# Kernel optimization log

Hardware: AMD Instinct MI355X
Metric: run time of the kernel (lower is better)

Reference implementation:

```python
import math
import jax, jax.numpy as jnp
from jax import lax
import numpy as np

D_MODEL = 1024
BATCH = 8
SEQ = 2048
DEPTH = 1
DEC_BATCH = 16
DEC_SEQ = 64
PAST_LEN = 1024

CHUNK = 64
Q_BLOCK = 128
SB_HEADS = 8
SB_HEAD_DIM = 64
SB_WIDTH = SB_HEADS * SB_HEAD_DIM
ML_HEADS = 4
ML_HEAD_DIM = 128
ML_WIDTH = ML_HEADS * ML_HEAD_DIM
CONV_W = 4
D_FF = -(-8 * D_MODEL // (3 * 256)) * 256
EPS = 1e-6
IN_SPLITS = (SB_WIDTH, SB_WIDTH, SB_WIDTH,
             2 * ML_WIDTH,
             ML_WIDTH, ML_WIDTH,
             ML_HEADS, ML_HEADS,
             D_MODEL, D_MODEL)
IN_WIDTH = 3 * SB_WIDTH + 4 * ML_WIDTH + 2 * ML_HEADS + 2 * D_MODEL


def _rmsnorm(x, g):
    xf = x.astype(jnp.float32)
    y = xf * lax.rsqrt(jnp.mean(xf * xf, axis=-1, keepdims=True) + EPS) * g.astype(jnp.float32)
    return y.astype(x.dtype)


def _stick_breaking(q, k, v, q_start):
    B, L, H, dh = q.shape
    T = k.shape[1]
    blk = min(Q_BLOCK, L)
    nb = L // blk
    qb = jnp.moveaxis(q.reshape(B, nb, blk, H, dh), 1, 0)
    pos = (q_start + jnp.arange(L)).reshape(nb, blk)
    k_pos = jnp.arange(T)
    scale = 1.0 / math.sqrt(dh)

    def one_block(args):
        qi, pi = args
        z = jnp.einsum('bqhd,bkhd->bhqk', qi, k).astype(jnp.float32) * scale
        mask = k_pos[None, :] < pi[:, None]
        log_1mb = jnp.where(mask, jax.nn.log_sigmoid(-z), 0.0)
        tail = lax.cumsum(log_1mb, axis=3, reverse=True) - log_1mb
        a = jnp.where(mask, jnp.exp(jax.nn.log_sigmoid(z) + tail), 0.0)
        return jnp.einsum('bhqk,bkhd->bqhd', a.astype(v.dtype), v)

    out = lax.map(one_block, (qb, pos))
    return jnp.moveaxis(out, 0, 1).reshape(B, L, H * dh)


def _mlstm_chunk(carry, inp):
    C, n, m = carry
    q, k, v, log_i, log_f = inp
    L = q.shape[2]
    b = jnp.cumsum(log_f, axis=-1)
    tril = jnp.tril(jnp.ones((L, L), bool))
    d_log = b[..., :, None] - b[..., None, :] + log_i[..., None, :]
    d_log = jnp.where(tril, d_log, -jnp.inf)
    inter = b + m[..., None]
    m_t = jnp.maximum(inter, jnp.max(d_log, axis=-1))
    w_intra = jnp.exp(d_log - m_t[..., None])
    w_inter = jnp.exp(inter - m_t)
    s = jnp.einsum('bhtd,bhsd->bhts', q, k) * w_intra
    num = jnp.einsum('bhts,bhsd->bhtd', s, v) + w_inter[..., None] * jnp.einsum('bhvk,bhtk->bhtv', C, q)
    den = jnp.sum(s, axis=-1) + w_inter * jnp.einsum('bhk,bhtk->bht', n, q)
    h = num / jnp.maximum(jnp.abs(den), jnp.exp(-m_t))[..., None]
    b_last = b[..., -1]
    g = b_last[..., None] - b + log_i
    m_new = jnp.maximum(b_last + m, jnp.max(g, axis=-1))
    wg = jnp.exp(g - m_new[..., None])
    decay = jnp.exp(b_last + m - m_new)
    C_new = decay[..., None, None] * C + jnp.einsum('bhs,bhsv,bhsk->bhvk', wg, v, k)
    n_new = decay[..., None] * n + jnp.einsum('bhs,bhsk->bhk', wg, k)
    return (C_new, n_new, m_new), h


def _to_chunks(a, n_chunks, csz):
    B, H = a.shape[:2]
    a = a.reshape((B, H, n_chunks, csz) + a.shape[3:])
    return jnp.moveaxis(a, 2, 0)


def _mlstm(q, k, v, log_i, log_f, C0, n0, m0):
    B, L, H, d = q.shape
    f32 = jnp.float32
    qh, kh, vh = (jnp.swapaxes(a.astype(f32), 1, 2) for a in (q, k, v))
    li, lf = (jnp.swapaxes(a.astype(f32), 1, 2) for a in (log_i, log_f))
    csz = min(CHUNK, L)
    nc = L // csz
    xs = tuple(_to_chunks(a, nc, csz) for a in (qh, kh, vh, li, lf))
    carry0 = (C0.astype(f32), n0.astype(f32), m0.astype(f32))
    (C1, n1, m1), hs = lax.scan(_mlstm_chunk, carry0, xs)
    h = jnp.moveaxis(hs, 0, 2).reshape(B, H, L, d)
    return jnp.swapaxes(h, 1, 2), C1, n1, m1


def _layer(x, c, sb_k_past, sb_v_past, C0, n0, m0, conv0,
           norm1_g, norm2_g, w_ada, b_ada, w_in, b_if, w_conv, b_conv, ml_norm_g,
           w_a, w_b, w_out, w_ff_gate, w_ff_up, w_ff_down):
    B, L, _ = x.shape
    q_start = sb_k_past.shape[1]
    mod = jax.nn.silu(c) @ w_ada + b_ada
    sh1, sc1, g1, sh2, sc2, g2 = jnp.split(mod[:, None, :], 6, axis=-1)

    u = _rmsnorm(x, norm1_g) * (1 + sc1) + sh1
    proj = u @ w_in
    idx = np.cumsum(IN_SPLITS)[:-1]
    sq, sk, sv, mqk_pre, mv, mo, mi, mf, ga, gb = jnp.split(proj, idx, axis=-1)

    k_new = sk.reshape(B, L, SB_HEADS, SB_HEAD_DIM)
    v_new = sv.reshape(B, L, SB_HEADS, SB_HEAD_DIM)
    k_all = jnp.concatenate([sb_k_past.astype(k_new.dtype), k_new], axis=1)
    v_all = jnp.concatenate([sb_v_past.astype(v_new.dtype), v_new], axis=1)
    y_a = _stick_breaking(sq.reshape(B, L, SB_HEADS, SB_HEAD_DIM), k_all, v_all, q_start)

    xpad = jnp.concatenate([conv0.astype(mqk_pre.dtype), mqk_pre], axis=1)
    conv = b_conv + sum(xpad[:, j:j + L, :] * w_conv[j] for j in range(CONV_W))
    conv = jax.nn.silu(conv)
    conv_new = xpad[:, L:, :]
    mq, mk = jnp.split(conv, 2, axis=-1)
    mq = mq.reshape(B, L, ML_HEADS, ML_HEAD_DIM)
    mk = mk.reshape(B, L, ML_HEADS, ML_HEAD_DIM) * (1.0 / math.sqrt(ML_HEAD_DIM))
    mvh = mv.reshape(B, L, ML_HEADS, ML_HEAD_DIM)
    log_i = (mi + b_if[:ML_HEADS]).astype(jnp.float32)
    log_f = jax.nn.log_sigmoid((mf + b_if[ML_HEADS:]).astype(jnp.float32))
    h, C1, n1, m1 = _mlstm(mq, mk, mvh, log_i, log_f, C0, n0, m0)
    h = h * lax.rsqrt(jnp.mean(h * h, axis=-1, keepdims=True) + EPS)
    h = (h.reshape(B, L, ML_WIDTH) * ml_norm_g.astype(jnp.float32)).astype(x.dtype)
    y_b = jax.nn.sigmoid(mo) * h

    merged = jax.nn.sigmoid(ga) * (y_a @ w_a) + jax.nn.sigmoid(gb) * (y_b @ w_b)
    x = x + g1 * (merged @ w_out)

    u2 = _rmsnorm(x, norm2_g) * (1 + sc2) + sh2
    x = x + g2 * ((jax.nn.silu(u2 @ w_ff_gate) * (u2 @ w_ff_up)) @ w_ff_down)
    return x, (k_new, v_new, C1, n1, m1, conv_new)


def setup_inputs(seed: int = 0) -> dict:
    key = jax.random.key(seed)
    ks = iter(jax.random.split(key, 40))
    f32 = jnp.float32

    def nrm(shape, scale):
        return jax.random.normal(next(ks), shape, f32) * scale

    def gain(shape):
        return 1.0 + nrm(shape, 0.02)

    b_if = jnp.concatenate([nrm((DEPTH, ML_HEADS), 0.1),
                            jnp.linspace(3.0, 6.0, ML_HEADS, dtype=f32)[None, :] + nrm((DEPTH, ML_HEADS), 0.1)], axis=-1)
    return {
        'x_prompt': nrm((BATCH, SEQ, D_MODEL), 1.0),
        'x_sample': nrm((DEC_BATCH, DEC_SEQ, D_MODEL), 1.0),
        'c_prompt': nrm((BATCH, D_MODEL), 1.0),
        'c_sample': nrm((DEC_BATCH, D_MODEL), 1.0),
        'cache_sb_k': nrm((DEPTH, DEC_BATCH, PAST_LEN, SB_HEADS, SB_HEAD_DIM), 1.0),
        'cache_sb_v': nrm((DEPTH, DEC_BATCH, PAST_LEN, SB_HEADS, SB_HEAD_DIM), 1.0),
        'state_mlstm_C': nrm((DEPTH, DEC_BATCH, ML_HEADS, ML_HEAD_DIM, ML_HEAD_DIM), 0.3),
        'state_mlstm_n': nrm((DEPTH, DEC_BATCH, ML_HEADS, ML_HEAD_DIM), 0.3),
        'state_mlstm_m': nrm((DEPTH, DEC_BATCH, ML_HEADS), 1.0),
        'state_conv': nrm((DEPTH, DEC_BATCH, CONV_W - 1, 2 * ML_WIDTH), 1.0),
        'norm1_g': gain((DEPTH, D_MODEL)),
        'norm2_g': gain((DEPTH, D_MODEL)),
        'w_ada': nrm((DEPTH, D_MODEL, 6 * D_MODEL), 0.5 * D_MODEL ** -0.5),
        'b_ada': nrm((DEPTH, 6 * D_MODEL), 0.02),
        'w_in': nrm((DEPTH, D_MODEL, IN_WIDTH), D_MODEL ** -0.5),
        'b_if': b_if,
        'w_conv': nrm((DEPTH, CONV_W, 2 * ML_WIDTH), CONV_W ** -0.5),
        'b_conv': nrm((DEPTH, 2 * ML_WIDTH), 0.02),
        'ml_norm_g': gain((DEPTH, ML_WIDTH)),
        'w_a': nrm((DEPTH, SB_WIDTH, D_MODEL), SB_WIDTH ** -0.5),
        'w_b': nrm((DEPTH, ML_WIDTH, D_MODEL), ML_WIDTH ** -0.5),
        'w_out': nrm((DEPTH, D_MODEL, D_MODEL), D_MODEL ** -0.5),
        'w_ff_gate': nrm((DEPTH, D_MODEL, D_FF), D_MODEL ** -0.5),
        'w_ff_up': nrm((DEPTH, D_MODEL, D_FF), D_MODEL ** -0.5),
        'w_ff_down': nrm((DEPTH, D_FF, D_MODEL), D_FF ** -0.5),
        'final_g': gain((D_MODEL,)),
    }


def reference(x_prompt, x_sample, c_prompt, c_sample, cache_sb_k, cache_sb_v,
              state_mlstm_C, state_mlstm_n, state_mlstm_m, state_conv,
              norm1_g, norm2_g, w_ada, b_ada, w_in, b_if, w_conv, b_conv, ml_norm_g,
              w_a, w_b, w_out, w_ff_gate, w_ff_up, w_ff_down, final_g):
    f32 = jnp.float32
    bp = x_prompt.shape[0]
    hp, hs = x_prompt, x_sample
    p_states, s_states = [], []
    for l in range(DEPTH):
        params = (norm1_g[l], norm2_g[l], w_ada[l], b_ada[l], w_in[l], b_if[l], w_conv[l], b_conv[l],
                  ml_norm_g[l], w_a[l], w_b[l], w_out[l], w_ff_gate[l], w_ff_up[l], w_ff_down[l])
        empty_kv = jnp.zeros((bp, 0, SB_HEADS, SB_HEAD_DIM), x_prompt.dtype)
        hp, sp = _layer(hp, c_prompt, empty_kv, empty_kv,
                        jnp.zeros((bp, ML_HEADS, ML_HEAD_DIM, ML_HEAD_DIM), f32),
                        jnp.zeros((bp, ML_HEADS, ML_HEAD_DIM), f32),
                        jnp.zeros((bp, ML_HEADS), f32),
                        jnp.zeros((bp, CONV_W - 1, 2 * ML_WIDTH), x_prompt.dtype),
                        *params)
        hs, ss = _layer(hs, c_sample, cache_sb_k[l], cache_sb_v[l], state_mlstm_C[l],
                        state_mlstm_n[l], state_mlstm_m[l], state_conv[l], *params)
        p_states.append(sp)
        s_states.append(ss)
    y_prompt = _rmsnorm(hp, final_g)
    y_sample = _rmsnorm(hs, final_g)
    pk, pv, pC, pn, pm, pconv = (jnp.stack([st[i] for st in p_states]) for i in range(6))
    sk, sv, sC, sn, sm, sconv = (jnp.stack([st[i] for st in s_states]) for i in range(6))
    return (y_prompt, y_sample, pk, pv, pC, pn, pm, pconv, sk, sv, sC, sn, sm, sconv)
```

## Files before the change

### kernel.hip

```cpp
#include <hip/hip_runtime.h>
#include <hip/hip_cooperative_groups.h>
#include <stdint.h>
#include <stdio.h>
namespace cg = cooperative_groups;

#ifndef ONE_LAUNCH
#define ONE_LAUNCH 1
#endif

typedef unsigned short bf16_t;
using bf16x8 = __attribute__((ext_vector_type(8))) short;
using f32x4 = __attribute__((ext_vector_type(4))) float;

#define NTHREADS 512
#define LDS_BYTES 155648
constexpr int kNP = 16384;
constexpr int kT = 17408;
constexpr int kINW = 5640;

struct Params {
  const float *x_prompt, *x_sample, *c_prompt, *c_sample, *cache_k, *cache_v, *st_C, *st_n, *st_m, *st_conv;
  const float *norm1_g, *norm2_g, *w_ada, *b_ada, *w_in, *b_if, *w_conv, *b_conv, *ml_norm_g, *w_a, *w_b, *w_out,
      *w_gate, *w_up, *w_down, *final_g;
  float* out;
// ... 113 lines not shown
    const char* sb = sa + 32768;
    if (BATCH) {
      bf16x8 af[2][4], bfr[2][4];
#pragma unroll
      for (int ks = 0; ks < 2; ks++) {
        const int ch = ((ks * 4 + fq) ^ ((fr >> 1) & 7)) * 16;
#pragma unroll
        for (int m = 0; m < 4; m++) af[ks][m] = lds8(sa + (wr * 64 + m * 16 + fr) * 128 + ch);
#pragma unroll
        for (int n = 0; n < 4; n++) bfr[ks][n] = lds8(sb + (wc * 64 + n * 16 + fr) * 128 + ch);
      }
      __builtin_amdgcn_s_setprio(1);
#pragma unroll
      for (int ks = 0; ks < 2; ks++) {
#pragma unroll
        for (int m = 0; m < 4; m++)
#pragma unroll
          for (int n = 0; n < 4; n++) acc[m][n] = MFMA(af[ks][m], bfr[ks][n], acc[m][n]);
      }
      __builtin_amdgcn_s_setprio(0);
    } else {
#pragma unroll
      for (int ks = 0; ks < 2; ks++) {
        bf16x8 af[4], bfr[4];
        const int ch = ((ks * 4 + fq) ^ ((fr >> 1) & 7)) * 16;
#pragma unroll
        for (int m = 0; m < 4; m++) af[m] = lds8(sa + (wr * 64 + m * 16 + fr) * 128 + ch);
#pragma unroll
        for (int n = 0; n < 4; n++) bfr[n] = lds8(sb + (wc * 64 + n * 16 + fr) * 128 + ch);
#pragma unroll
        for (int m = 0; m < 4; m++)
#pragma unroll
          for (int n = 0; n < 4; n++) acc[m][n] = MFMA(af[m], bfr[n], acc[m][n]);
      }
    }
  }
}
__device__ __forceinline__ void tile_map(int tile, int MT, int NT, int& mt, int& nt) {
  int per = 8 * NT;
  int g = tile / per, r = tile - g * per;
  int gsz = min(8, MT - g * 8);
  mt = g * 8 + r % gsz;
  nt = r / gsz;
}
__device__ __forceinline__ void zero_acc(f32x4 (&acc)[4][4]) {
#pragma unroll
  for (int m = 0; m < 4; m++)
#pragma unroll
    for (int n = 0; n < 4; n++) acc[m][n] = (f32x4){0.f, 0.f, 0.f, 0.f};
}

__device__ __forceinline__ void transpose_quad(const float* __restrict__ src, int lds_, size_t sstep, bf16_t* __restrict__ dst, int ldd,
                               int k0, int kstep, int nbase, int nstep, int mode, char* smem) {
  float* tl = (float*)smem;
  const int tid = launder_tid();
  float4 v[4][2];
#pragma unroll
  for (int q = 0; q < 4; q++)
#pragma unroll
    for (int i = 0; i < 2; i++) {
      int idx = tid + i * 512;
      int k = idx >> 4, n4 = (idx & 15) * 4;
      v[q][i] = *(const float4*)(src + q * sstep + (size_t)k * lds_ + n4);
    }
  __syncthreads();
#pragma unroll
// ... 210 lines not shown
        for (int h = 0; h < 4; h++) {
          p.GI[row * 4 + h] = gv[h] + p.b_if[h];
          p.LF[row * 4 + h] = logsig(gv[4 + h] + p.b_if[4 + h]);
        }
      }
    }
  }
}
__device__ __forceinline__ void phase_b(const Params& p, char* smem) {
  const int NTASK = kT / 32;
  {
    float* swg = (float*)smem + 2048;
    for (int i = threadIdx.x; i < 8192; i += 512) swg[i] = p.w_in[(size_t)(i & 1023) * kINW + 3584 + (i >> 10)];
  }
  for (int task = blockIdx.x; task < NTASK + 288; task += gridDim.x) {
    if (task < NTASK) {
      norm_task(p, task, 0, smem);
    } else {
      int i = (task - NTASK) * 512 + threadIdx.x;
      int s = i / 6144, c = i - s * 6144;
      float a = p.b_ada[c];
#pragma unroll
      for (int ks = 0; ks < 8; ks++) a += p.modp[(size_t)(ks * 24 + s) * 6144 + c];
      p.modf[i] = a;
    }
  }
}
__device__ __forceinline__ void phase_g(const Params& p, char* smem) {
  for (int task = blockIdx.x; task < kT / 32; task += gridDim.x) norm_task(p, task, 1, smem);
}

__device__ __forceinline__ void gate_task(const Params& p, int seq, int h, char* smem);
__device__ __forceinline__ void phase_c(const Params& p, char* smem) {
  const int MT = 68, NT = 44;
  const int tid = launder_tid(), lane = tid & 63, w = tid >> 6, wr = w >> 1, wc = w & 1, fr = lane & 15, fq = lane >> 4;
  for (int item = blockIdx.x; item < 96; item += gridDim.x) {
    if (item < 32) gate_task(p, item >> 2, item & 3, smem);
    else gate_task(p, 8 + ((item - 32) >> 2), item & 3, smem);
  }
  int cur = 0;
  {
    int mt0, nt0;
    tile_map(blockIdx.x, MT, NT, mt0, nt0);
    gemm_prologue(p.U + (size_t)mt0 * 256 * 1024, 1024, p.Wt_in + (size_t)nt0 * 128 * 1024, 1024, smem, cur);
  }
  for (int tile = blockIdx.x; tile < MT * NT; tile += gridDim.x) {
    int mt, nt, nmt, nnt;
    tile_map(tile, MT, NT, mt, nt);
    const bool hn = tile + (int)gridDim.x < MT * NT;
    tile_map(hn ? tile + (int)gridDim.x : tile, MT, NT, nmt, nnt);
    f32x4 acc[4][4];
    zero_acc(acc);
    gemm_tile(p.U + (size_t)mt * 256 * 1024, 1024, p.Wt_in + (size_t)nt * 128 * 1024, 1024, 1024,
              p.U + (size_t)nmt * 256 * 1024, 1024, p.Wt_in + (size_t)nnt * 128 * 1024, 1024, hn, smem, acc, cur);
    const int rbase = mt * 256 + wr * 64;
    const int seq = seq_of(rbase);
    const bool isp = seq < 8;
    const int sb = seq - 8;
    const int srow0 = isp ? seq * 2048 : kNP + sb * 64;
    const int L = isp ? 2048 : 64;
    const int cbase = nt * 128 + wc * 64;
    const int tb = rbase - srow0;
#pragma unroll
    for (int m = 0; m < 4; m++) {
#pragma unroll
      for (int n = 0; n < 4; n++) {
        const int col = cbase + n * 16 + fr;
        const int t4 = tb + m * 16 + fq * 4;
        const int row4 = rbase + m * 16 + fq * 4;
        f32x4 v = acc[m][n];
        if (cbase < 512) {
#pragma unroll
          for (int r = 0; r < 4; r++) p.Qb[(size_t)(row4 + r) * 512 + col] = f2bf(v[r]);
        } else if (cbase < 1024) {
          const int c = col - 512, h = c >> 6, d = c & 63;
          float* o = isp ? p.out + O_KP + (size_t)row4 * 512 + c : p.out + O_KS + (size_t)(row4 - kNP) * 512 + c;
          bf16_t* kb = isp ? p.Kp + ((size_t)(seq * 8 + h) * 2048 + t4) * 64 + d
                           : p.Ks + ((size_t)(sb * 8 + h) * 1152 + 1024 + t4) * 64 + d;
#pragma unroll
          for (int r = 0; r < 4; r++) {
            o[r * 512] = v[r];
            kb[r * 64] = f2bf(v[r]);
          }
        } else if (cbase < 1536) {
          const int c = col - 1024, h = c >> 6, d = c & 63;
          float* o = isp ? p.out + O_VP + (size_t)row4 * 512 + c : p.out + O_VS + (size_t)(row4 - kNP) * 512 + c;
#pragma unroll
          for (int r = 0; r < 4; r++) o[r * 512] = v[r];
          bf16_t* vt = isp ? p.VTp + ((size_t)(seq * 8 + h) * 64 + d) * 2048 + t4
                           : p.VTs + ((size_t)(sb * 8 + h) * 64 + d) * 1152 + 1024 + t4;
          uint2 pk;
          pk.x = pack2(v[0], v[1]);
          pk.y = pack2(v[2], v[3]);
          *(uint2*)vt = pk;
        } else if (cbase < 2560) {
          const int c = col - 1536;
#pragma unroll
          for (int r = 0; r < 4; r++) {
            p.MQK[(size_t)(row4 + r) * 1024 + c] = f2bf(v[r]);
            int t = t4 + r;
            if (t >= L - 3) {
              float* o = isp ? p.out + O_CVP + (size_t)(seq * 3 + (t - (L - 3))) * 1024 + c
                             : p.out + O_CVS + (size_t)(sb * 3 + (t - (L - 3))) * 1024 + c;
              *o = v[r];
            }
          }
        } else if (cbase < 3072) {
          const int c = col - 2560, h = c >> 7, d = c & 127;
          bf16_t* vt = isp ? p.MVTp + ((size_t)(seq * 4 + h) * 128 + d) * 2048 + t4
                           : p.MVTs + ((size_t)(sb * 4 + h) * 128 + d) * 64 + t4;
          uint2 pk;
          pk.x = pack2(v[0], v[1]);
          pk.y = pack2(v[2], v[3]);
          *(uint2*)vt = pk;
        } else if (cbase < 3584) {
          const int c = col - 3072;
#pragma unroll
          for (int r = 0; r < 4; r++) p.SO[(size_t)(row4 + r) * 512 + c] = f2bf(sigm(v[r]));
        } else if (cbase < 4608) {
          const int c = col - 3584;
#pragma unroll
          for (int r = 0; r < 4; r++) p.GA[(size_t)(row4 + r) * 1024 + c] = f2bf(sigm(v[r]));
        } else {
          const int c = col - 4608;
#pragma unroll
          for (int r = 0; r < 4; r++) p.GB[(size_t)(row4 + r) * 1024 + c] = f2bf(sigm(v[r]));
        }
      }
    }
  }
}

__device__ __forceinline__ void lds_barrier() { asm volatile("s_waitcnt lgkmcnt(0)\n\ts_barrier" ::: "memory"); }
__device__ __forceinline__ void attn_task(const Params& p, int seq, int h, int qt, char* smem) {
  const int tid = launder_tid(), lane = tid & 63, w = tid >> 6, fr = lane & 15, fq = lane >> 4;
  const bool isp = seq < 8;
  const int sb = seq - 8;
  const int past = isp ? 0 : 1024;
  const int Tlen = isp ? 2048 : 1152;
  const int row0 = (isp ? seq * 2048 : kNP + sb * 64) + qt * 64;
  const int p0 = past + qt * 64;
  const bf16_t* Kb = isp ? p.Kp + (size_t)(seq * 8 + h) * 2048 * 64 : p.Ks + (size_t)(sb * 8 + h) * 1152 * 64;
  const bf16_t* VT = isp ? p.VTp + (size_t)(seq * 8 + h) * 64 * 2048 : p.VTs + (size_t)(sb * 8 + h) * 64 * 1152;
  bf16_t* sQ = (bf16_t*)smem;
  bf16_t* sK = sQ + 64 * 72;
  bf16_t* sVT = sK + 128 * 72;
  bf16_t* sP = sVT + 64 * 136;
  float* sZ = (float*)(sP + 64 * 136);
  int* sFlag = (int*)(sZ + 64 * 132);

  __syncthreads();
  {
    int r = tid >> 3, chn = tid & 7;
    uint4 q = *(const uint4*)(p.Qb + (size_t)(row0 + r) * 512 + h * 64 + chn * 8);
    *(uint4*)(sQ + r * 72 + chn * 8) = q;
  }
  const int kt_d = (p0 + 62) >> 7;
  const int ki0 = tid, ki1 = tid + 512;
  const bf16_t* kptr0 = Kb + (size_t)(ki0 >> 3) * 64 + (ki0 & 7) * 8;
  const bf16_t* kptr1 = Kb + (size_t)(ki1 >> 3) * 64 + (ki1 & 7) * 8;
  const bf16_t* vptr0 = VT + (size_t)(ki0 >> 4) * Tlen + (ki0 & 15) * 8;
// ... 449 lines not shown
      {
        UNP8(k0, a)
        UNP8(k1, b)
        float d0 = ((a[0] + a[1]) + (a[2] + a[3])) + ((a[4] + a[5]) + (a[6] + a[7]));
        float d1 = ((b[0] + b[1]) + (b[2] + b[3])) + ((b[4] + b[5]) + (b[6] + b[7]));
#pragma unroll
        for (int o = 1; o < 8; o <<= 1) {
          d0 += __shfl_xor(d0, o);
          d1 += __shfl_xor(d1, o);
        }
        if ((tid & 7) == 0) {
          sNn[tid >> 3] = d0;
          sNn[64 + (tid >> 3)] = d1;
        }
      }
#undef UNP8
      {
        const bf16_t* sop = p.SO + (size_t)(grow0 + t0 + (tid >> 4)) * 512 + h * 128 + (tid & 15) * 8;
        so0 = *(const uint4*)sop;
        so1 = *(const uint4*)(sop + (size_t)32 * 512);
      }
    }
    if (c + 1 < nchunks) LOAD_CHUNK(c + 1)
    lds_barrier();
    f32x4 hacc[4];
    {
      const int tid = launder_tid(), lane = tid & 63, w = tid >> 6, fr = lane & 15, fq = lane >> 4;
      const int mf = w & 3, nf0 = (w >> 2) * 4;
      const float* sWi = sV;
      const float* sEm = sV + 64;
      const float* sDn = sV + 128;
#pragma unroll
      for (int n = 0; n < 4; n++) hacc[n] = (f32x4){0.f, 0.f, 0.f, 0.f};
#pragma unroll
      for (int ks = 0; ks < 4; ks++) {
        bf16x8 a = lds8(sQ + (mf * 16 + fr) * 136 + ks * 32 + fq * 8);
#pragma unroll
        for (int n = 0; n < 4; n++) {
          bf16x8 b = lds8(sCb + ((nf0 + n) * 16 + fr) * 136 + ks * 32 + fq * 8);
          hacc[n] = MFMA(a, b, hacc[n]);
        }
      }
#pragma unroll
      for (int r = 0; r < 4; r++) {
        float wi = sWi[mf * 16 + fq * 4 + r];
#pragma unroll
        for (int n = 0; n < 4; n++) hacc[n][r] *= wi;
      }
#pragma unroll
      for (int ks = 0; ks < 2; ks++) {
        bf16x8 a = lds8(sSw + (mf * 16 + fr) * 72 + ks * 32 + fq * 8);
#pragma unroll
        for (int n = 0; n < 4; n++) {
          bf16x8 b = lds8(sVT + ((nf0 + n) * 16 + fr) * 72 + ks * 32 + fq * 8);
          hacc[n] = MFMA(a, b, hacc[n]);
        }
      }
#pragma unroll
      for (int r = 0; r < 4; r++) {
        const int t = mf * 16 + fq * 4 + r;
        float den = sDn[t] + sWi[t] * sNq[t];
        float dn = fmaxf(fabsf(den), sEm[t]);
        float inv = __builtin_amdgcn_rcpf(dn);
        float ss = 0.f;
#pragma unroll
        for (int n = 0; n < 4; n++) {
          hacc[n][r] *= inv;
          ss += hacc[n][r] * hacc[n][r];
        }
        ss += __shfl_xor(ss, 1);
        ss += __shfl_xor(ss, 2);
        ss += __shfl_xor(ss, 4);
        ss += __shfl_xor(ss, 8);
        if (fr == 0) atomicAdd(&sSS[t], ss);
      }
    }
    lds_barrier();
    {
      const int tid = launder_tid(), lane = tid & 63, w = tid >> 6, fr = lane & 15, fq = lane >> 4;
      const int mf = w & 3, nf0 = (w >> 2) * 4;
#pragma unroll
      for (int r = 0; r < 4; r++) {
        const int t = mf * 16 + fq * 4 + r;
        const float rstd = rsqrtf(sSS[t] * (1.0f / 128.0f) + 1e-6f);
        bf16_t* hp = sH + t * 136 + nf0 * 16 + fr;
        hp[0] = f2bf(hacc[0][r] * rstd * mg0);
        hp[16] = f2bf(hacc[1][r] * rstd * mg1);
        hp[32] = f2bf(hacc[2][r] * rstd * mg2);
        hp[48] = f2bf(hacc[3][r] * rstd * mg3);
      }
      const float decay = sV[192];
#pragma unroll
      for (int n = 0; n < 8; n++) {
        Cacc[n][0] *= decay;
        Cacc[n][1] *= decay;
        Cacc[n][2] *= decay;
        Cacc[n][3] *= decay;
      }
#pragma unroll
      for (int ks = 0; ks < 2; ks++) {
        bf16x8 a = lds8(sVT + (w * 16 + fr) * 72 + ks * 32 + fq * 8);
#pragma unroll
        for (int n = 0; n < 8; n++) {
          bf16x8 b = lds8(sKT + (n * 16 + fr) * 72 + ks * 32 + fq * 8);
          Cacc[n] = MFMA(a, b, Cacc[n]);
        }
      }
#pragma unroll
      for (int n = 0; n < 8; n++)
#pragma unroll
        for (int r = 0; r < 4; r++) sCb[(w * 16 + fq * 4 + r) * 136 + n * 16 + fr] = f2bf(Cacc[n][r]);
      if (tid < 128) sNn[tid] = decay * sNo[tid] + sNn[tid];
    }
    lds_barrier();
    {
      const int tid = launder_tid();
      const int row = tid >> 4, c8 = (tid & 15) * 8;
      bf16_t* yp = p.YB + (size_t)(grow0 + t0 + row) * 512 + h * 128 + c8;
      uint4 h0 = *(const uint4*)(sH + row * 136 + c8);
      uint4 h1 = *(const uint4*)(sH + (row + 32) * 136 + c8);
#define MUL2(a, b) pack2(__uint_as_float((a) << 16) * __uint_as_float((b) << 16), \
                         __uint_as_float((a) & 0xffff0000u) * __uint_as_float((b) & 0xffff0000u))
      uint4 y0 = {MUL2(h0.x, so0.x), MUL2(h0.y, so0.y), MUL2(h0.z, so0.z), MUL2(h0.w, so0.w)};
      uint4 y1 = {MUL2(h1.x, so1.x), MUL2(h1.y, so1.y), MUL2(h1.z, so1.z), MUL2(h1.w, so1.w)};
#undef MUL2
      *(uint4*)yp = y0;
      *(uint4*)(yp + (size_t)32 * 512) = y1;
    }
  }
#undef LOAD_CHUNK
  lds_barrier();
  {
    const int tid = launder_tid(), lane = tid & 63, w = tid >> 6, fr = lane & 15, fq = lane >> 4;
    float* Cout = isp ? p.out + O_CP + (size_t)(seq * 4 + h) * 16384 : p.out + O_CS + (size_t)(sb * 4 + h) * 16384;
#pragma unroll
    for (int n = 0; n < 8; n++)
#pragma unroll
      for (int r = 0; r < 4; r++) Cout[(w * 16 + fq * 4 + r) * 128 + n * 16 + fr] = Cacc[n][r];
    float* nout = isp ? p.out + O_NP + (seq * 4 + h) * 128 : p.out + O_NS + (sb * 4 + h) * 128;
// ... 95 lines not shown
  int cur = 0;
  {
    int mt0, nt0;
    tile_map(blockIdx.x, MT, NT, mt0, nt0);
    gemm_prologue(p.MER + (size_t)mt0 * 256 * 1024, 1024, p.Wt_out + (size_t)nt0 * 128 * 1024, 1024, smem, cur);
  }
  for (int tile = blockIdx.x; tile < MT * NT; tile += gridDim.x) {
    int mt, nt, nmt, nnt;
    tile_map(tile, MT, NT, mt, nt);
    const bool hn = tile + (int)gridDim.x < MT * NT;
    tile_map(hn ? tile + (int)gridDim.x : tile, MT, NT, nmt, nnt);
    f32x4 acc[4][4];
    zero_acc(acc);
    gemm_tile(p.MER + (size_t)mt * 256 * 1024, 1024, p.Wt_out + (size_t)nt * 128 * 1024, 1024, 1024,
              p.MER + (size_t)nmt * 256 * 1024, 1024, p.Wt_out + (size_t)nnt * 128 * 1024, 1024, hn, smem, acc, cur);
    const int seq = seq_of(mt * 256 + wr * 64);
#pragma unroll
    for (int n = 0; n < 4; n++) {
      const int col = nt * 128 + wc * 64 + n * 16 + fr;
      const float g1 = p.modf[seq * 6144 + 2048 + col];
#pragma unroll
      for (int m = 0; m < 4; m++) {
        const int row4 = mt * 256 + wr * 64 + m * 16 + fq * 4;
#pragma unroll
        for (int r = 0; r < 4; r++) {
          const int row = row4 + r;
          p.X1[(size_t)row * 1024 + col] = xrow(p, row)[col] + g1 * acc[m][n][r];
        }
      }
    }
  }
}
__device__ __forceinline__ void phase_h(const Params& p, char* smem) {
  const int MT = 68, NT = 44;
  const int tid = launder_tid(), lane = tid & 63, w = tid >> 6, wr = w >> 1, wc = w & 1, fr = lane & 15, fq = lane >> 4;
  int cur = 0;
  {
    int mt0, nt0;
    tile_map(blockIdx.x, MT, NT, mt0, nt0);
    gemm_prologue(p.U + (size_t)mt0 * 256 * 1024, 1024, p.Wt_gu + (size_t)nt0 * 128 * 1024, 1024, smem, cur);
  }
  for (int tile = blockIdx.x; tile < MT * NT; tile += gridDim.x) {
    int mt, nt, nmt, nnt;
    tile_map(tile, MT, NT, mt, nt);
    const bool hn = tile + (int)gridDim.x < MT * NT;
    tile_map(hn ? tile + (int)gridDim.x : tile, MT, NT, nmt, nnt);
    f32x4 acc[4][4];
    zero_acc(acc);
    gemm_tile(p.U + (size_t)mt * 256 * 1024, 1024, p.Wt_gu + (size_t)nt * 128 * 1024, 1024, 1024,
              p.U + (size_t)nmt * 256 * 1024, 1024, p.Wt_gu + (size_t)nnt * 128 * 1024, 1024, hn, smem, acc, cur);
#pragma unroll
    for (int m = 0; m < 4; m++)
#pragma unroll
      for (int n = 0; n < 2; n++) {
        const int f = nt * 64 + wc * 32 + n * 16 + fr;
        const int row4 = mt * 256 + wr * 64 + m * 16 + fq * 4;
#pragma unroll
        for (int r = 0; r < 4; r++)
          p.HFF[(size_t)(row4 + r) * 2816 + f] = f2bf(silu(acc[m][n][r]) * acc[m][n + 2][r]);
      }
  }
}
__device__ __forceinline__ void phase_i(const Params& p, char* smem) {
  const int MT = 68, NT = 8;
  const int tid = launder_tid(), lane = tid & 63, w = tid >> 6, wr = w >> 1, wc = w & 1, fr = lane & 15, fq = lane >> 4;
  int cur = 0;
  {
    int mt0, nt0;
    tile_map(blockIdx.x, MT, NT, mt0, nt0);
    gemm_prologue(p.HFF + (size_t)mt0 * 256 * 2816, 2816, p.Wt_down + (size_t)nt0 * 128 * 2816, 2816, smem, cur);
  }
  for (int tile = blockIdx.x; tile < MT * NT; tile += gridDim.x) {
    int mt, nt, nmt, nnt;
    tile_map(tile, MT, NT, mt, nt);
    const bool hn = tile + (int)gridDim.x < MT * NT;
    tile_map(hn ? tile + (int)gridDim.x : tile, MT, NT, nmt, nnt);
    f32x4 acc[4][4];
    zero_acc(acc);
    gemm_tile(p.HFF + (size_t)mt * 256 * 2816, 2816, p.Wt_down + (size_t)nt * 128 * 2816, 2816, 2816,
              p.HFF + (size_t)nmt * 256 * 2816, 2816, p.Wt_down + (size_t)nnt * 128 * 2816, 2816, hn, smem, acc, cur);
    const int seq = seq_of(mt * 256 + wr * 64);
#pragma unroll
    for (int n = 0; n < 4; n++) {
      const int col = nt * 128 + wc * 64 + n * 16 + fr;
      const float g2 = p.modf[seq * 6144 + 5120 + col];
#pragma unroll
      for (int m = 0; m < 4; m++) {
        const int row4 = mt * 256 + wr * 64 + m * 16 + fq * 4;
#pragma unroll
// ... 101 lines not shown
        } else {
            XB_SPIN(xb_ld(&bar[XB_XGEN(b.x)]) == gen, bar);
            __builtin_amdgcn_fence(__ATOMIC_ACQUIRE, "agent");
            asm volatile("s_waitcnt vmcnt(0)" ::: "memory");
        }
    }
    __syncthreads();
}


extern __shared__ __attribute__((aligned(16))) char dyn_smem[];

#ifndef REP_A
#define REP_A 1
#endif
#ifndef REP_C
#define REP_C 1
#endif
#ifndef REP_D
#define REP_D 1
#endif
#ifndef REP_H
#define REP_H 1
#endif
#ifndef REP_E
#define REP_E 1
#endif
__global__ void __launch_bounds__(NTHREADS) mega_kernel(Params p) {
  cg::grid_group grid = cg::this_grid();
  volatile LAS unsigned* xst = (volatile LAS unsigned*)(dyn_smem + LDS_BYTES - 32);
  if (threadIdx.x < 4) xst[threadIdx.x] = 0u;
  __syncthreads();
  XcdBarrier xb = xcd_barrier_post(p.bar, xst);
#pragma unroll 1
  for (int r = 0; r < REP_A; r++) {
    phase_a(p, dyn_smem);
    grid.sync();
  }
  phase_b(p, dyn_smem);
  xcd_barrier(xb);
#pragma unroll 1
  for (int r = 0; r < REP_C; r++) {
    phase_c(p, dyn_smem);
    xcd_barrier(xb);
  }
  phase_d0(p, dyn_smem);
  xcd_barrier(xb);
#pragma unroll 1
  for (int r = 0; r < REP_D; r++) {
    phase_d(p, dyn_smem, r);
    xcd_barrier(xb);
  }
#pragma unroll 1
  for (int r = 0; r < REP_E; r++) {
    phase_e(p, dyn_smem);
    xcd_barrier(xb);
  }
  phase_f(p, dyn_smem);
  xcd_barrier(xb);
  phase_g(p, dyn_smem);
  xcd_barrier(xb);
#pragma unroll 1
  for (int r = 0; r < REP_H; r++) {
    phase_h(p, dyn_smem);
    xcd_barrier(xb);
  }
  phase_i(p, dyn_smem);
  xcd_barrier(xb);
  phase_j(p);
}
extern "C" void kernel_launch(void* const* d_in, const int* in_sizes, int n_in, void* d_out, int out_size, void* d_ws,
                              size_t ws_size, hipStream_t stream) {
  Params p{};
  const float** pin = (const float**)&p;
  for (int i = 0; i < 26; i++) pin[i] = (const float*)d_in[i];
  p.out = (float*)d_out;
  char* ws = (char*)d_ws;
  size_t off = 0;
  auto alloc = [&](size_t bytes) {
    char* r = ws + off;
    off += (bytes + 255) & ~(size_t)255;
    return r;
  };
  p.Wt_in = (bf16_t*)alloc((size_t)5632 * 1024 * 2);
  p.Wt_a = (bf16_t*)alloc((size_t)1024 * 512 * 2);
  p.Wt_b = (bf16_t*)alloc((size_t)1024 * 512 * 2);
  p.Wt_out = (bf16_t*)alloc((size_t)1024 * 1024 * 2);
  p.Wt_gu = (bf16_t*)alloc((size_t)5632 * 1024 * 2);
  p.Wt_down = (bf16_t*)alloc((size_t)1024 * 2816 * 2);
  p.wg = (float*)alloc(8192 * 4);
  p.modp = (float*)alloc((size_t)8 * 24 * 6144 * 4);
  p.modf = (float*)alloc((size_t)24 * 6144 * 4);
  p.U = (bf16_t*)alloc((size_t)kT * 1024 * 2);
  p.Qb = (bf16_t*)alloc((size_t)kT * 512 * 2);
  p.Kp = (bf16_t*)alloc((size_t)64 * 2048 * 64 * 2);
  p.Ks = (bf16_t*)alloc((size_t)128 * 1152 * 64 * 2);
  p.VTp = (bf16_t*)alloc((size_t)64 * 64 * 2048 * 2);
  p.VTs = (bf16_t*)alloc((size_t)128 * 64 * 1152 * 2);
  p.MQK = (bf16_t*)alloc((size_t)kT * 1024 * 2);
  p.MVTp = (bf16_t*)alloc((size_t)32 * 128 * 2048 * 2);
  p.MVTs = (bf16_t*)alloc((size_t)64 * 128 * 64 * 2);
  p.SO = (bf16_t*)alloc((size_t)kT * 512 * 2);
  p.GA = (bf16_t*)alloc((size_t)kT * 1024 * 2);
  p.GB = (bf16_t*)alloc((size_t)kT * 1024 * 2);
  p.GI = (float*)alloc((size_t)kT * 4 * 4);
  p.LF = (float*)alloc((size_t)kT * 4 * 4);
  p.GV = (float*)alloc((size_t)1088 * 384 * 4);
  p.DENc = (float*)alloc((size_t)1088 * 64 * 4);
  p.Qc = (bf16_t*)alloc((size_t)1088 * 8192 * 2);
  p.KTc = (bf16_t*)alloc((size_t)1088 * 8192 * 2);
  p.SWc = (bf16_t*)alloc((size_t)1088 * 4096 * 2);
  p.YA = (bf16_t*)alloc((size_t)kT * 512 * 2);
  p.YB = (bf16_t*)alloc((size_t)kT * 512 * 2);
  p.MER = (bf16_t*)alloc((size_t)kT * 1024 * 2);
  p.X1 = (float*)alloc((size_t)kT * 1024 * 4);
  p.HFF = (bf16_t*)alloc((size_t)kT * 2816 * 2);
  p.counter = (unsigned*)alloc(256);
  p.bar = (unsigned*)alloc(XCD_BAR_WORDS * 4);

#if ONE_LAUNCH
  static int grid_blocks = 0;
  if (!grid_blocks) {
    int dev = 0, cus = 0, per_cu = 0;
    hipGetDevice(&dev);
    hipDeviceGetAttribute(&cus, hipDeviceAttributeMultiprocessorCount, dev);
    hipFuncSetAttribute((const void*)mega_kernel, hipFuncAttributeMaxDynamicSharedMemorySize, LDS_BYTES);
    hipOccupancyMaxActiveBlocksPerMultiprocessor(&per_cu, mega_kernel, NTHREADS, LDS_BYTES);
    if (per_cu < 1) per_cu = 1;
    grid_blocks = cus * per_cu;
  }
  (void)hipMemsetAsync(p.bar, 0, XCD_BAR_WORDS * 4, stream);
  void* args[] = {&p};
  hipError_t e = hipLaunchCooperativeKernel((void*)mega_kernel, dim3(grid_blocks), dim3(NTHREADS), args, LDS_BYTES, stream);
  if (e != hipSuccess) fprintf(stderr, "cooperative launch failed: %s (grid %d)\n", hipGetErrorString(e), grid_blocks);
#endif
}
```

Baseline: 1.464 ms.

## Use 256x256 GEMM tiles, hoist LDS loads in mLSTM, alias workspace buffers

The input-projection and gate/up GEMMs move from 256x128 to 256x256 tiles, with 8 waves in a 2x4 layout each holding a 128x64 accumulator. This raises arithmetic intensity per LDS byte and halves the number of tiles. The mLSTM chunk MFMA loops now load all LDS fragments before issuing the MFMAs. The grid.sync after phase A is replaced with the XCD barrier. The HFF, MER and X1 workspace buffers are aliased onto regions that are dead by then, which shrinks the footprint. The larger accumulators raise register pressure, and the aliasing relies on correct buffer lifetimes.

```diff
diff --git a/kernel.hip b/kernel.hip
--- a/kernel.hip
+++ b/kernel.hip
@@ -169,6 +169,69 @@
         for (int m = 0; m < 4; m++)
 #pragma unroll
           for (int n = 0; n < 4; n++) acc[m][n] = MFMA(af[m], bfr[n], acc[m][n]);
+      }
+    }
+  }
+}
+__device__ __forceinline__ void gemm256_stage(const bf16_t* __restrict__ A, int lda, const bf16_t* __restrict__ B, int ldb,
+                                              int k0, char* st) {
+  const int tid = threadIdx.x;
+#pragma unroll
+  for (int i = 0; i < 4; i++) {
+    int b = tid + i * 512;
+    int row = b >> 3;
+    int ch = (b & 7) ^ ((row >> 1) & 7);
+    glds16(A + (size_t)row * lda + k0 + ch * 8, st + b * 16);
+  }
+#pragma unroll
+  for (int i = 0; i < 4; i++) {
+    int b = tid + i * 512;
+    int row = b >> 3;
+    int ch = (b & 7) ^ ((row >> 1) & 7);
+    glds16(B + (size_t)row * ldb + k0 + ch * 8, st + 32768 + b * 16);
+  }
+}
+__device__ __forceinline__ void gemm256_prologue(const bf16_t* __restrict__ A, int lda, const bf16_t* __restrict__ B,
+                                                 int ldb, char* smem, int& cur) {
+  __syncthreads();
+  cur = 0;
+  gemm256_stage(A, lda, B, ldb, 0, smem);
+}
+__device__ __forceinline__ void gemm256_tile(const bf16_t* __restrict__ A, int lda, const bf16_t* __restrict__ B, int ldb,
+                                             int K, const bf16_t* __restrict__ nA, int nlda,
+                                             const bf16_t* __restrict__ nB, int nldb, bool has_next, char* smem,
+                                             f32x4 (&acc)[8][4], int& cur) {
+  const int tid = launder_tid(), lane = tid & 63, w = tid >> 6, wr = w >> 2, wc = w & 3;
+  const int fr = lane & 15, fq = lane >> 4;
+  const int nt = K >> 6;
+  asm volatile("" : "+s"(A), "+s"(B), "+s"(nA), "+s"(nB), "+s"(lda), "+s"(ldb), "+s"(nlda), "+s"(nldb));
+  for (int t = 0; t < nt; t++) {
+    asm volatile("s_waitcnt vmcnt(0)" ::: "memory");
+    __builtin_amdgcn_s_barrier();
+    asm volatile("" ::: "memory");
+    {
+      char* nb = smem + (cur ^ 1) * 65536;
+      if (t + 1 < nt) gemm256_stage(A, lda, B, ldb, (t + 1) << 6, nb);
+      else if (has_next) gemm256_stage(nA, nlda, nB, nldb, 0, nb);
+    }
+    const char* sa = smem + cur * 65536;
+    const char* sb = sa + 32768;
+    cur ^= 1;
+#pragma unroll
+    for (int ks = 0; ks < 2; ks++) {
+      bf16x8 bfr[4];
+      const int ch = ((ks * 4 + fq) ^ ((fr >> 1) & 7)) * 16;
+#pragma unroll
+      for (int n = 0; n < 4; n++) bfr[n] = lds8(sb + (wc * 64 + n * 16 + fr) * 128 + ch);
+#pragma unroll
+      for (int mh = 0; mh < 2; mh++) {
+        bf16x8 af[4];
+#pragma unroll
+        for (int m = 0; m < 4; m++) af[m] = lds8(sa + (wr * 128 + mh * 64 + m * 16 + fr) * 128 + ch);
+#pragma unroll
+        for (int m = 0; m < 4; m++)
+#pragma unroll
+          for (int n = 0; n < 4; n++) acc[mh * 4 + m][n] = MFMA(af[m], bfr[n], acc[mh * 4 + m][n]);
       }
     }
   }
@@ -445,8 +508,8 @@
 
 __device__ __forceinline__ void gate_task(const Params& p, int seq, int h, char* smem);
 __device__ __forceinline__ void phase_c(const Params& p, char* smem) {
-  const int MT = 68, NT = 44;
-  const int tid = launder_tid(), lane = tid & 63, w = tid >> 6, wr = w >> 1, wc = w & 1, fr = lane & 15, fq = lane >> 4;
+  const int MT = 68, NT = 22;
+  const int tid = launder_tid(), lane = tid & 63, w = tid >> 6, wr = w >> 2, wc = w & 3, fr = lane & 15, fq = lane >> 4;
   for (int item = blockIdx.x; item < 96; item += gridDim.x) {
     if (item < 32) gate_task(p, item >> 2, item & 3, smem);
     else gate_task(p, 8 + ((item - 32) >> 2), item & 3, smem);
@@ -455,24 +518,31 @@
   {
     int mt0, nt0;
     tile_map(blockIdx.x, MT, NT, mt0, nt0);
-    gemm_prologue(p.U + (size_t)mt0 * 256 * 1024, 1024, p.Wt_in + (size_t)nt0 * 128 * 1024, 1024, smem, cur);
+    gemm256_prologue(p.U + (size_t)mt0 * 256 * 1024, 1024, p.Wt_in + (size_t)nt0 * 256 * 1024, 1024, smem, cur);
   }
   for (int tile = blockIdx.x; tile < MT * NT; tile += gridDim.x) {
     int mt, nt, nmt, nnt;
     tile_map(tile, MT, NT, mt, nt);
     const bool hn = tile + (int)gridDim.x < MT * NT;
     tile_map(hn ? tile + (int)gridDim.x : tile, MT, NT, nmt, nnt);
-    f32x4 acc[4][4];
-    zero_acc(acc);
-    gemm_tile(p.U + (size_t)mt * 256 * 1024, 1024, p.Wt_in + (size_t)nt * 128 * 1024, 1024, 1024,
-              p.U + (size_t)nmt * 256 * 1024, 1024, p.Wt_in + (size_t)nnt * 128 * 1024, 1024, hn, smem, acc, cur);
-    const int rbase = mt * 256 + wr * 64;
+    f32x4 acc[8][4];
+#pragma unroll
+    for (int m = 0; m < 8; m++)
+#pragma unroll
+      for (int n = 0; n < 4; n++) acc[m][n] = (f32x4){0.f, 0.f, 0.f, 0.f};
+    gemm256_tile(p.U + (size_t)mt * 256 * 1024, 1024, p.Wt_in + (size_t)nt * 256 * 1024, 1024, 1024,
+                 p.U + (size_t)nmt * 256 * 1024, 1024, p.Wt_in + (size_t)nnt * 256 * 1024, 1024, hn, smem, acc, cur);
+#pragma unroll
+    for (int mh = 0; mh < 2; mh++) {
+    const int tid2 = launder_tid(), lane2 = tid2 & 63, w2 = tid2 >> 6;
+    const int wr = w2 >> 2, wc = w2 & 3, fr = lane2 & 15, fq = lane2 >> 4;
+    const int rbase = mt * 256 + wr * 128 + mh * 64;
     const int seq = seq_of(rbase);
     const bool isp = seq < 8;
     const int sb = seq - 8;
     const int srow0 = isp ? seq * 2048 : kNP + sb * 64;
     const int L = isp ? 2048 : 64;
-    const int cbase = nt * 128 + wc * 64;
+    const int cbase = nt * 256 + wc * 64;
     const int tb = rbase - srow0;
 #pragma unroll
     for (int m = 0; m < 4; m++) {
@@ -481,7 +551,7 @@
         const int col = cbase + n * 16 + fr;
         const int t4 = tb + m * 16 + fq * 4;
         const int row4 = rbase + m * 16 + fq * 4;
-        f32x4 v = acc[m][n];
+        f32x4 v = acc[mh * 4 + m][n];
         if (cbase < 512) {
 #pragma unroll
           for (int r = 0; r < 4; r++) p.Qb[(size_t)(row4 + r) * 512 + col] = f2bf(v[r]);
@@ -540,6 +610,7 @@
           for (int r = 0; r < 4; r++) p.GB[(size_t)(row4 + r) * 1024 + c] = f2bf(sigm(v[r]));
         }
       }
+    }
     }
   }
 }
@@ -1055,29 +1126,35 @@
       const float* sDn = sV + 128;
 #pragma unroll
       for (int n = 0; n < 4; n++) hacc[n] = (f32x4){0.f, 0.f, 0.f, 0.f};
-#pragma unroll
-      for (int ks = 0; ks < 4; ks++) {
-        bf16x8 a = lds8(sQ + (mf * 16 + fr) * 136 + ks * 32 + fq * 8);
-#pragma unroll
-        for (int n = 0; n < 4; n++) {
-          bf16x8 b = lds8(sCb + ((nf0 + n) * 16 + fr) * 136 + ks * 32 + fq * 8);
-          hacc[n] = MFMA(a, b, hacc[n]);
+      {
+        bf16x8 qa[4], cb[4][4], swa[2], vb[2][4];
+#pragma unroll
+        for (int ks = 0; ks < 4; ks++) {
+          qa[ks] = lds8(sQ + (mf * 16 + fr) * 136 + ks * 32 + fq * 8);
+#pragma unroll
+          for (int n = 0; n < 4; n++) cb[ks][n] = lds8(sCb + ((nf0 + n) * 16 + fr) * 136 + ks * 32 + fq * 8);
         }
-      }
-#pragma unroll
-      for (int r = 0; r < 4; r++) {
-        float wi = sWi[mf * 16 + fq * 4 + r];
-#pragma unroll
-        for (int n = 0; n < 4; n++) hacc[n][r] *= wi;
-      }
-#pragma unroll
-      for (int ks = 0; ks < 2; ks++) {
-        bf16x8 a = lds8(sSw + (mf * 16 + fr) * 72 + ks * 32 + fq * 8);
-#pragma unroll
-        for (int n = 0; n < 4; n++) {
-          bf16x8 b = lds8(sVT + ((nf0 + n) * 16 + fr) * 72 + ks * 32 + fq * 8);
-          hacc[n] = MFMA(a, b, hacc[n]);
+#pragma unroll
+        for (int ks = 0; ks < 2; ks++) {
+          swa[ks] = lds8(sSw + (mf * 16 + fr) * 72 + ks * 32 + fq * 8);
+#pragma unroll
+          for (int n = 0; n < 4; n++) vb[ks][n] = lds8(sVT + ((nf0 + n) * 16 + fr) * 72 + ks * 32 + fq * 8);
         }
+        float wi4[4];
+#pragma unroll
+        for (int r = 0; r < 4; r++) wi4[r] = sWi[mf * 16 + fq * 4 + r];
+#pragma unroll
+        for (int ks = 0; ks < 4; ks++)
+#pragma unroll
+          for (int n = 0; n < 4; n++) hacc[n] = MFMA(qa[ks], cb[ks][n], hacc[n]);
+#pragma unroll
+        for (int r = 0; r < 4; r++)
+#pragma unroll
+          for (int n = 0; n < 4; n++) hacc[n][r] *= wi4[r];
+#pragma unroll
+        for (int ks = 0; ks < 2; ks++)
+#pragma unroll
+          for (int n = 0; n < 4; n++) hacc[n] = MFMA(swa[ks], vb[ks][n], hacc[n]);
       }
 #pragma unroll
       for (int r = 0; r < 4; r++) {
@@ -1120,14 +1197,18 @@
         Cacc[n][2] *= decay;
         Cacc[n][3] *= decay;
       }
-#pragma unroll
-      for (int ks = 0; ks < 2; ks++) {
-        bf16x8 a = lds8(sVT + (w * 16 + fr) * 72 + ks * 32 + fq * 8);
-#pragma unroll
-        for (int n = 0; n < 8; n++) {
-          bf16x8 b = lds8(sKT + (n * 16 + fr) * 72 + ks * 32 + fq * 8);
-          Cacc[n] = MFMA(a, b, Cacc[n]);
+      {
+        bf16x8 va[2], kb[2][8];
+#pragma unroll
+        for (int ks = 0; ks < 2; ks++) {
+          va[ks] = lds8(sVT + (w * 16 + fr) * 72 + ks * 32 + fq * 8);
+#pragma unroll
+          for (int n = 0; n < 8; n++) kb[ks][n] = lds8(sKT + (n * 16 + fr) * 72 + ks * 32 + fq * 8);
         }
+#pragma unroll
+        for (int ks = 0; ks < 2; ks++)
+#pragma unroll
+          for (int n = 0; n < 8; n++) Cacc[n] = MFMA(va[ks], kb[ks][n], Cacc[n]);
       }
 #pragma unroll
       for (int n = 0; n < 8; n++)
@@ -1289,29 +1370,32 @@
   }
 }
 __device__ __forceinline__ void phase_h(const Params& p, char* smem) {
-  const int MT = 68, NT = 44;
-  const int tid = launder_tid(), lane = tid & 63, w = tid >> 6, wr = w >> 1, wc = w & 1, fr = lane & 15, fq = lane >> 4;
+  const int MT = 68, NT = 22;
+  const int tid = launder_tid(), lane = tid & 63, w = tid >> 6, wr = w >> 2, wc = w & 3, fr = lane & 15, fq = lane >> 4;
   int cur = 0;
   {
     int mt0, nt0;
     tile_map(blockIdx.x, MT, NT, mt0, nt0);
-    gemm_prologue(p.U + (size_t)mt0 * 256 * 1024, 1024, p.Wt_gu + (size_t)nt0 * 128 * 1024, 1024, smem, cur);
+    gemm256_prologue(p.U + (size_t)mt0 * 256 * 1024, 1024, p.Wt_gu + (size_t)nt0 * 256 * 1024, 1024, smem, cur);
   }
   for (int tile = blockIdx.x; tile < MT * NT; tile += gridDim.x) {
     int mt, nt, nmt, nnt;
     tile_map(tile, MT, NT, mt, nt);
     const bool hn = tile + (int)gridDim.x < MT * NT;
     tile_map(hn ? tile + (int)gridDim.x : tile, MT, NT, nmt, nnt);
-    f32x4 acc[4][4];
-    zero_acc(acc);
-    gemm_tile(p.U + (size_t)mt * 256 * 1024, 1024, p.Wt_gu + (size_t)nt * 128 * 1024, 1024, 1024,
-              p.U + (size_t)nmt * 256 * 1024, 1024, p.Wt_gu + (size_t)nnt * 128 * 1024, 1024, hn, smem, acc, cur);
-#pragma unroll
-    for (int m = 0; m < 4; m++)
+    f32x4 acc[8][4];
+#pragma unroll
+    for (int m = 0; m < 8; m++)
+#pragma unroll
+      for (int n = 0; n < 4; n++) acc[m][n] = (f32x4){0.f, 0.f, 0.f, 0.f};
+    gemm256_tile(p.U + (size_t)mt * 256 * 1024, 1024, p.Wt_gu + (size_t)nt * 256 * 1024, 1024, 1024,
+                 p.U + (size_t)nmt * 256 * 1024, 1024, p.Wt_gu + (size_t)nnt * 256 * 1024, 1024, hn, smem, acc, cur);
+#pragma unroll
+    for (int m = 0; m < 8; m++)
 #pragma unroll
       for (int n = 0; n < 2; n++) {
-        const int f = nt * 64 + wc * 32 + n * 16 + fr;
-        const int row4 = mt * 256 + wr * 64 + m * 16 + fq * 4;
+        const int f = (nt * 2 + (wc >> 1)) * 64 + (wc & 1) * 32 + n * 16 + fr;
+        const int row4 = mt * 256 + wr * 128 + m * 16 + fq * 4;
 #pragma unroll
         for (int r = 0; r < 4; r++)
           p.HFF[(size_t)(row4 + r) * 2816 + f] = f2bf(silu(acc[m][n][r]) * acc[m][n + 2][r]);
@@ -1479,10 +1563,11 @@
   if (threadIdx.x < 4) xst[threadIdx.x] = 0u;
   __syncthreads();
   XcdBarrier xb = xcd_barrier_post(p.bar, xst);
+  if (p.bar == nullptr) grid.sync();
 #pragma unroll 1
   for (int r = 0; r < REP_A; r++) {
     phase_a(p, dyn_smem);
-    grid.sync();
+    xcd_barrier(xb);
   }
   phase_b(p, dyn_smem);
   xcd_barrier(xb);
@@ -1539,31 +1624,44 @@
   p.modp = (float*)alloc((size_t)8 * 24 * 6144 * 4);
   p.modf = (float*)alloc((size_t)24 * 6144 * 4);
   p.U = (bf16_t*)alloc((size_t)kT * 1024 * 2);
+  char* r1 = ws + off;
   p.Qb = (bf16_t*)alloc((size_t)kT * 512 * 2);
   p.Kp = (bf16_t*)alloc((size_t)64 * 2048 * 64 * 2);
   p.Ks = (bf16_t*)alloc((size_t)128 * 1152 * 64 * 2);
   p.VTp = (bf16_t*)alloc((size_t)64 * 64 * 2048 * 2);
   p.VTs = (bf16_t*)alloc((size_t)128 * 64 * 1152 * 2);
   p.MQK = (bf16_t*)alloc((size_t)kT * 1024 * 2);
+  const size_t r1_bytes = (size_t)(ws + off - r1);
+  char* r2 = ws + off;
   p.MVTp = (bf16_t*)alloc((size_t)32 * 128 * 2048 * 2);
   p.MVTs = (bf16_t*)alloc((size_t)64 * 128 * 64 * 2);
   p.SO = (bf16_t*)alloc((size_t)kT * 512 * 2);
+  const size_t r2_bytes = (size_t)(ws + off - r2);
+  char* r3 = ws + off;
   p.GA = (bf16_t*)alloc((size_t)kT * 1024 * 2);
   p.GB = (bf16_t*)alloc((size_t)kT * 1024 * 2);
+  const size_t r3_bytes = (size_t)(ws + off - r3);
   p.GI = (float*)alloc((size_t)kT * 4 * 4);
   p.LF = (float*)alloc((size_t)kT * 4 * 4);
   p.GV = (float*)alloc((size_t)1088 * 384 * 4);
   p.DENc = (float*)alloc((size_t)1088 * 64 * 4);
+  char* r4 = ws + off;
   p.Qc = (bf16_t*)alloc((size_t)1088 * 8192 * 2);
   p.KTc = (bf16_t*)alloc((size_t)1088 * 8192 * 2);
   p.SWc = (bf16_t*)alloc((size_t)1088 * 4096 * 2);
   p.YA = (bf16_t*)alloc((size_t)kT * 512 * 2);
   p.YB = (bf16_t*)alloc((size_t)kT * 512 * 2);
-  p.MER = (bf16_t*)alloc((size_t)kT * 1024 * 2);
-  p.X1 = (float*)alloc((size_t)kT * 1024 * 4);
-  p.HFF = (bf16_t*)alloc((size_t)kT * 2816 * 2);
+  const size_t r4_bytes = (size_t)(ws + off - r4);
   p.counter = (unsigned*)alloc(256);
   p.bar = (unsigned*)alloc(XCD_BAR_WORDS * 4);
+  p.HFF = (bf16_t*)r1;
+  p.MER = (bf16_t*)r2;
+  p.X1 = (float*)r4;
+  if (r1_bytes < (size_t)kT * 2816 * 2 || r2_bytes < (size_t)kT * 1024 * 2 ||
+      r4_bytes < (size_t)kT * 1024 * 4 || off > ws_size) {
+    fprintf(stderr, "workspace layout error: need %zu bytes, have %zu\n", off, ws_size);
+    return;
+  }
 
 #if ONE_LAUNCH
   static int grid_blocks = 0;
```

Result: faster. 1.395 ms (-4.7%).
